# Kernel tuning notes

Measured on AMD Instinct MI355X. Metric: run time of the kernel, lower is better.

Reference implementation:

```python
"""Two layers of a hybrid bidirectional encoder trunk applied to two request groups with shared weights.
Inputs: x_prompt (BATCH, SEQ, D_MODEL), x_sample (DEC_BATCH, DEC_SEQ, D_MODEL), per-layer weights stacked on a
leading DEPTH axis, one shared T5 relative-position bias table (N_BUCKETS, DIFF_HEADS + DIL_HEADS).
Outputs: (y_prompt (BATCH, SEQ, D_MODEL), y_sample (DEC_BATCH, DEC_SEQ, D_MODEL)).
Layer: x += 1/2 SwiGLU(rms(x)); x += W_out[concat(shortconv | diff-attn | dilated-attn)](rms(x)); x += 1/2 SwiGLU(rms(x)); x = rms(x).
"""
import math
import jax, jax.numpy as jnp
from jax import lax


D_MODEL = 1024
BATCH = 1
SEQ = 16384
DEPTH = 2
DEC_BATCH = 2
DEC_SEQ = 16384

HEAD_DIM = 64
CONV_CH = 384
CONV_WIDTH = 3
DIFF_HEADS = 4
DIFF_QK_DIM = 32
DIFF_V_DIM = 2 * DIFF_QK_DIM
DIL_HEADS = 6
DIL_PAIRS = ((128, 1), (512, 4), (2048, 16))
DIL_HALF = 64
N_BUCKETS = 32
MAX_DISTANCE = 1024
D_FF = 2816
Q_BLOCK = 128
EPS = 1e-6
MIX_WIDTH = CONV_CH + DIFF_HEADS * DIFF_V_DIM + DIL_HEADS * HEAD_DIM
W_CONV = 3 * CONV_CH
W_DIFF_QK = DIFF_HEADS * 2 * DIFF_QK_DIM
W_DIFF_V = DIFF_HEADS * DIFF_V_DIM
W_DIL = DIL_HEADS * HEAD_DIM
IN_WIDTH = W_CONV + 2 * W_DIFF_QK + W_DIFF_V + 3 * W_DIL
SPLITS = (CONV_CH, 2 * CONV_CH, W_CONV,
          W_CONV + W_DIFF_QK, W_CONV + 2 * W_DIFF_QK, W_CONV + 2 * W_DIFF_QK + W_DIFF_V,
          W_CONV + 2 * W_DIFF_QK + W_DIFF_V + W_DIL, W_CONV + 2 * W_DIFF_QK + W_DIFF_V + 2 * W_DIL)


def rms_norm(x, g):
    xf = x.astype(jnp.float32)
    y = xf * lax.rsqrt(jnp.mean(xf * xf, axis=-1, keepdims=True) + EPS)
    return (y * g.astype(jnp.float32)).astype(x.dtype)


def rel_bucket(rel):
    """T5 bidirectional bucket of rel = key_pos - query_pos (int32)."""
    nb = N_BUCKETS // 2
    max_exact = nb // 2
    ret = jnp.where(rel > 0, nb, 0)
    n = jnp.abs(rel)
    nf = jnp.maximum(n, 1).astype(jnp.float32)
    large = max_exact + (jnp.log(nf / max_exact) / math.log(MAX_DISTANCE / max_exact)
                         * (nb - max_exact)).astype(jnp.int32)
    large = jnp.minimum(large, nb - 1)
    return ret + jnp.where(n < max_exact, n, large)


def swiglu(h, w_gu, w_down):
    g, u = jnp.split(h @ w_gu, 2, axis=-1)
    return (jax.nn.silu(g) * u) @ w_down


def short_conv(u, w):
    """Centred depthwise width-3 convolution over positions. u: (B,S,C), w: (3,C)."""
    c = u.shape[-1]
    return lax.conv_general_dilated(u, w[:, None, :].astype(u.dtype), window_strides=(1,),
                                    padding=((CONV_WIDTH // 2, CONV_WIDTH // 2),),
                                    dimension_numbers=('NWC', 'WIO', 'NWC'), feature_group_count=c)


def diff_attention(q, k, v, bias_tab, lam, lam_init, sub_g):
    """q,k: (B,S,H,2,dq) normalised+scaled; v: (B,S,H,dv); bias_tab: (N_BUCKETS,H)."""
    b, s_len, h, _, dq = q.shape
    dv = v.shape[-1]
    nblk = s_len // Q_BLOCK
    qb = q.reshape(b, nblk, Q_BLOCK, h, 2, dq).swapaxes(0, 1)
    kpos = jnp.arange(s_len)

    def block(args):
        qblk, i = args
        qpos = i * Q_BLOCK + jnp.arange(Q_BLOCK)
        bias = bias_tab[rel_bucket(kpos[None, :] - qpos[:, None])].astype(jnp.float32)
        s = jnp.einsum('bqhcd,bkhcd->bchqk', qblk, k).astype(jnp.float32) \
            + jnp.transpose(bias, (2, 0, 1))[None, None]
        p = jax.nn.softmax(s, axis=-1)
        w = p[:, 0] - lam * p[:, 1]
        return jnp.einsum('bhqk,bkhd->bqhd', w.astype(v.dtype), v)

    out = lax.map(block, (qb, jnp.arange(nblk)))
    out = out.swapaxes(0, 1).reshape(b, s_len, h, dv)
    out = rms_norm(out, sub_g) * (1.0 - lam_init)
    return out.reshape(b, s_len, h * dv)


def dilated_attention(q, k, v, bias_tab):
    """q,k,v: (B,S,H,d); each (window,dilation) branch gathers keys at offsets dilation*m, |m|<=DIL_HALF;
    branch outputs merged with weights proportional to their softmax denominators."""
    b, s_len, h, d = q.shape
    nblk = s_len // Q_BLOCK
    m = jnp.arange(-DIL_HALF, DIL_HALF + 1)
    offs = [m * r for (_, r) in DIL_PAIRS]
    biases = [bias_tab[rel_bucket(o)].T.astype(jnp.float32) for o in offs]
    qb = q.reshape(b, nblk, Q_BLOCK, h, d).swapaxes(0, 1)

    def block(args):
        qblk, i = args
        qpos = i * Q_BLOCK + jnp.arange(Q_BLOCK)
        outs, lses = [], []
        for off, bias in zip(offs, biases):
            idx = qpos[:, None] + off[None, :]
            valid = (idx >= 0) & (idx < s_len)
            idx = jnp.clip(idx, 0, s_len - 1)
            kg = k[:, idx]
            vg = v[:, idx]
            s = jnp.einsum('bqhd,bqjhd->bhqj', qblk, kg).astype(jnp.float32) + bias[None, :, None, :]
            s = jnp.where(valid[None, None], s, -jnp.inf)
            lse = jax.nn.logsumexp(s, axis=-1, keepdims=True)
            p = jnp.exp(s - lse)
            outs.append(jnp.einsum('bhqj,bqjhd->bqhd', p.astype(v.dtype), vg).astype(jnp.float32))
            lses.append(lse[..., 0])
        alpha = jax.nn.softmax(jnp.stack(lses), axis=0)
        alpha = jnp.swapaxes(alpha, 2, 3)[..., None]
        return jnp.sum(alpha * jnp.stack(outs), axis=0).astype(v.dtype)

    out = lax.map(block, (qb, jnp.arange(nblk)))
    return out.swapaxes(0, 1).reshape(b, s_len, h * d)


def trunk(x, p):
    b, s_len, _ = x.shape
    for l in range(DEPTH):
        lam_init = 0.8 - 0.6 * math.exp(-0.3 * l)
        x = x + 0.5 * swiglu(rms_norm(x, p['ffn1_norm'][l]), p['ffn1_w_gu'][l], p['ffn1_w_down'][l])
        h = rms_norm(x, p['mix_norm'][l])
        proj = h @ p['w_in'][l]
        (u, bg, cg, dq, dk, dv, lq, lk, lv) = jnp.split(proj, SPLITS, axis=-1)
        y_a = bg * short_conv(cg * u, p['conv_w'][l])
        dq = rms_norm(dq.reshape(b, s_len, DIFF_HEADS, 2, DIFF_QK_DIM), p['diff_q_norm'][l]) * (DIFF_QK_DIM ** -0.5)
        dk = rms_norm(dk.reshape(b, s_len, DIFF_HEADS, 2, DIFF_QK_DIM), p['diff_k_norm'][l])
        dv = dv.reshape(b, s_len, DIFF_HEADS, DIFF_V_DIM)
        lq1 = p['lambda_q1'][l].astype(jnp.float32)
        lk1 = p['lambda_k1'][l].astype(jnp.float32)
        lq2 = p['lambda_q2'][l].astype(jnp.float32)
        lk2 = p['lambda_k2'][l].astype(jnp.float32)
        lam = jnp.exp(jnp.sum(lq1 * lk1)) - jnp.exp(jnp.sum(lq2 * lk2)) + lam_init
        y_b = diff_attention(dq, dk, dv, p['rel_bias'][:, :DIFF_HEADS], lam, lam_init, p['diff_sub_norm'][l])
        lq = rms_norm(lq.reshape(b, s_len, DIL_HEADS, HEAD_DIM), p['dil_q_norm'][l]) * (HEAD_DIM ** -0.5)
        lk = rms_norm(lk.reshape(b, s_len, DIL_HEADS, HEAD_DIM), p['dil_k_norm'][l])
        lv = lv.reshape(b, s_len, DIL_HEADS, HEAD_DIM)
        y_c = dilated_attention(lq, lk, lv, p['rel_bias'][:, DIFF_HEADS:])
        x = x + jnp.concatenate([y_a, y_b.astype(x.dtype), y_c], axis=-1) @ p['w_out'][l]
        x = x + 0.5 * swiglu(rms_norm(x, p['ffn2_norm'][l]), p['ffn2_w_gu'][l], p['ffn2_w_down'][l])
        x = rms_norm(x, p['final_norm'][l])
    return x


def setup_inputs(seed: int = 0) -> dict:
    key = jax.random.key(seed)
    ks = jax.random.split(key, 24)
    f32 = jnp.float32

    def nrm(k, shape, scale):
        return jax.random.normal(k, shape, f32) * scale

    def gain(k, shape):
        return 1.0 + 0.02 * jax.random.normal(k, shape, f32)

    return {
        'x_prompt': nrm(ks[0], (BATCH, SEQ, D_MODEL), 1.0),
        'x_sample': nrm(ks[1], (DEC_BATCH, DEC_SEQ, D_MODEL), 1.0),
        'ffn1_norm': gain(ks[2], (DEPTH, D_MODEL)),
        'ffn1_w_gu': nrm(ks[3], (DEPTH, D_MODEL, 2 * D_FF), D_MODEL ** -0.5),
        'ffn1_w_down': nrm(ks[4], (DEPTH, D_FF, D_MODEL), D_FF ** -0.5),
        'mix_norm': gain(ks[5], (DEPTH, D_MODEL)),
        'w_in': nrm(ks[6], (DEPTH, D_MODEL, IN_WIDTH), D_MODEL ** -0.5),
        'conv_w': nrm(ks[7], (DEPTH, CONV_WIDTH, CONV_CH), CONV_WIDTH ** -0.5),
        'diff_q_norm': gain(ks[8], (DEPTH, DIFF_QK_DIM)),
        'diff_k_norm': gain(ks[9], (DEPTH, DIFF_QK_DIM)),
        'lambda_q1': nrm(ks[10], (DEPTH, DIFF_QK_DIM), 0.1),
        'lambda_k1': nrm(ks[11], (DEPTH, DIFF_QK_DIM), 0.1),
        'lambda_q2': nrm(ks[12], (DEPTH, DIFF_QK_DIM), 0.1),
        'lambda_k2': nrm(ks[13], (DEPTH, DIFF_QK_DIM), 0.1),
        'diff_sub_norm': gain(ks[14], (DEPTH, DIFF_V_DIM)),
        'dil_q_norm': gain(ks[15], (DEPTH, HEAD_DIM)),
        'dil_k_norm': gain(ks[16], (DEPTH, HEAD_DIM)),
        'w_out': nrm(ks[17], (DEPTH, MIX_WIDTH, D_MODEL), MIX_WIDTH ** -0.5),
        'ffn2_norm': gain(ks[18], (DEPTH, D_MODEL)),
        'ffn2_w_gu': nrm(ks[19], (DEPTH, D_MODEL, 2 * D_FF), D_MODEL ** -0.5),
        'ffn2_w_down': nrm(ks[20], (DEPTH, D_FF, D_MODEL), D_FF ** -0.5),
        'final_norm': gain(ks[21], (DEPTH, D_MODEL)),
        'rel_bias': nrm(ks[22], (N_BUCKETS, DIFF_HEADS + DIL_HEADS), 0.2),
    }


def reference(x_prompt, x_sample, ffn1_norm, ffn1_w_gu, ffn1_w_down, mix_norm, w_in, conv_w,
              diff_q_norm, diff_k_norm, lambda_q1, lambda_k1, lambda_q2, lambda_k2, diff_sub_norm,
              dil_q_norm, dil_k_norm, w_out, ffn2_norm, ffn2_w_gu, ffn2_w_down, final_norm, rel_bias):
    p = dict(ffn1_norm=ffn1_norm, ffn1_w_gu=ffn1_w_gu, ffn1_w_down=ffn1_w_down, mix_norm=mix_norm,
             w_in=w_in, conv_w=conv_w, diff_q_norm=diff_q_norm, diff_k_norm=diff_k_norm,
             lambda_q1=lambda_q1, lambda_k1=lambda_k1, lambda_q2=lambda_q2, lambda_k2=lambda_k2,
             diff_sub_norm=diff_sub_norm, dil_q_norm=dil_q_norm, dil_k_norm=dil_k_norm, w_out=w_out,
             ffn2_norm=ffn2_norm, ffn2_w_gu=ffn2_w_gu, ffn2_w_down=ffn2_w_down, final_norm=final_norm,
             rel_bias=rel_bias)
    y_prompt = trunk(x_prompt, p)
    y_sample = trunk(x_sample, p)
    return (y_prompt, y_sample)
```

## Files before the change

### kernel.hip

```cpp
#include <hip/hip_runtime.h>
#include <hip/hip_cooperative_groups.h>
#include <cstdio>
#include <cstdint>
namespace cg = cooperative_groups;

#define LAS __attribute__((address_space(3)))
#define GAS __attribute__((address_space(1)))
typedef unsigned short bf16_t;
typedef short bf16x8 __attribute__((ext_vector_type(8)));
typedef short s16x4 __attribute__((ext_vector_type(4)));
typedef float f32x4 __attribute__((ext_vector_type(4)));
typedef float f32x16 __attribute__((ext_vector_type(16)));
typedef unsigned u32x4 __attribute__((ext_vector_type(4)));
typedef unsigned u32x2 __attribute__((ext_vector_type(2)));

constexpr int SEQ = 16384, NSEQ = 3, M = NSEQ * SEQ, D = 1024, FF = 2816, NIN = 3072, DEPTH = 2;
constexpr float EPS = 1e-6f, LOG2E = 1.4426950408889634f;
constexpr int PC_BG = 0, PC_DQ = 384, PC_LQ = 640, PC_U = 1024, PC_CG = 1408, PC_DK = 1792, PC_DV = 2048, PC_LK = 2304, PC_LV = 2688;
constexpr size_t WO_GU1 = 0, WO_D1 = 5767168, WO_IN = 8650752, WO_OUT = 11796480, WO_GU2 = 12845056, WO_D2 = 18612224, W_LAYER = 21495808;
constexpr size_t MiB = 1u << 20;
constexpr size_t WS_SS1 = 0;
constexpr size_t WS_CTL = 1 * MiB, CTL_BYTES = 65536;
constexpr size_t WS_PAR = 768 * 1024;
constexpr int P_CONV = 0, P_DQN = 2304, P_DKN = 2368, P_LQ1 = 2432, P_LK1 = 2496, P_LQ2 = 2560, P_LK2 = 2624, P_SUBN = 2688, P_LQN = 2816, P_LKN = 2944, P_FIN = 3072, P_RB = 5120;
constexpr size_t WS_W = 2 * MiB, WS_XB = 84 * MiB, WS_R = 180 * MiB, WS_SSP2 = 468 * MiB, WS_SSP3 = 472 * MiB, WS_SSPA = 476 * MiB, WS_SSPB = 480 * MiB, WS_END = 484 * MiB;
constexpr int LDS_BYTES = 136192, LDS_BAR_OFF = 135168;
constexpr int TDIFF_OFF = 65536, TDIFF_STRIDE = 1472, TDIL_OFF = TDIFF_OFF + 4 * TDIFF_STRIDE * 4, TDIL_STRIDE = 1792, MISC_OFF = TDIL_OFF + 6 * TDIL_STRIDE * 4;
constexpr int DOFF = 720;

typedef float f32x2_t __attribute__((ext_vector_type(2))); typedef __bf16 bf16x2_t __attribute__((ext_vector_type(2)));
__device__ __forceinline__ unsigned cvt_pk_bf16(float lo, float hi) { f32x2_t v = {lo, hi}; bf16x2_t b = __builtin_convertvector(v, bf16x2_t); return __builtin_bit_cast(unsigned, b); }
__device__ __forceinline__ float bf2f(unsigned short b) { return __uint_as_float(((unsigned)b) << 16); }
__device__ __forceinline__ float wave_sum(float v) {
#pragma unroll
    for (int o = 1; o < 64; o <<= 1) v += __shfl_xor(v, o);
    return v;
}
__device__ __forceinline__ float wave_max(float v) {
#pragma unroll
    for (int o = 1; o < 64; o <<= 1) v = fmaxf(v, __shfl_xor(v, o));
    return v;
}

namespace pg8 {
constexpr int BM = 256, BK = 64, HALF = 128, HTB = HALF * BK * 2, STAGE_BYTES = 8 * HTB, NXCD = 8, WGM = 8;
__host__ __device__ __forceinline__ int lds_byte(int r, int c) { const int st = (r >> 4) * 2 + (c >> 5), rr = r & 15, cc = c & 31, ob = rr * 64 + cc * 2; return st * 1024 + (ob ^ (((ob >> 9) & 1) << 5)); }
__host__ __device__ __forceinline__ void stage_rc(int b, int& R, int& C) { const int st = b / 1024, sb = b % 1024, swz = sb ^ (((sb >> 9) & 1) << 5); R = (st >> 1) * 16 + swz / 64; C = (st & 1) * 32 + (swz % 64) / 2; }
__host__ __device__ __forceinline__ int perm32(int rho) { const int n = rho >> 4, i = rho & 15; return 8 * (i >> 2) + 4 * n + (i & 3); }

struct Unit { int pm, pn; };
struct Gemm { const bf16_t* A; const bf16_t* Bt; int M, N, K, lda; };

struct StaticOrder {
    int nM, nN, nwg, G, c;
    __device__ void init(int M_, int N_, int G_, int c_) { nM = M_ / BM; nN = N_ / BM; nwg = nM * nN; G = G_; c = c_; }
    __device__ bool next(int i, Unit& u) const {
        const long L = (long)i * G + c; if (L >= nwg) return false;
        int wgid = (int)L; { const int q = nwg / NXCD, r = nwg % NXCD, xcd = wgid % NXCD, off = wgid / NXCD; wgid = (xcd < r ? xcd * (q + 1) : r * (q + 1) + (xcd - r) * q) + off; }
        const int nig = WGM * nN, gid = wgid / nig, fm = gid * WGM, gsz = (nM - fm) < WGM ? (nM - fm) : WGM;
        u.pm = fm + ((wgid % nig) % gsz); u.pn = (wgid % nig) / gsz; return true;
    }
};


template <int NP> __device__ __forceinline__ float row_ss(const float* ss, int row) {
    if (NP == 1) return ss[row];
    const f32x4* p = (const f32x4*)(ss + (size_t)row * 16);
    const f32x4 a = p[0], b = p[1], c = p[2], d = p[3];
    return ((a[0] + a[1]) + (a[2] + a[3])) + ((b[0] + b[1]) + (b[2] + b[3])) + ((c[0] + c[1]) + (c[2] + c[3])) + ((d[0] + d[1]) + (d[2] + d[3]));
}
template <int NP> struct EpiSwiGLU {
    bf16_t* H; const float* ss; const float* ssb;
    __device__ __forceinline__ void operator()(const f32x4 (&acc)[2][2][4][2], const Unit& u, int wr, int wc, int fr, int fq) const {
        const int row0 = u.pm * BM + wr * 64 + fr, col0 = u.pn * 128 + wc * 32 + 8 * fq;
#pragma unroll
        for (int ai = 0; ai < 2; ++ai)
#pragma unroll
            for (int m = 0; m < 4; ++m) {
                const int row = row0 + ai * HALF + m * 16;
                float rs;
                if (NP == 32) { const float r0 = __builtin_amdgcn_rsqf(row_ss<16>(ss, row) * (1.0f / 1024.0f) + EPS); rs = r0 * __builtin_amdgcn_rsqf(r0 * r0 * row_ss<16>(ssb, row) * (1.0f / 1024.0f) + EPS); }
                else rs = __builtin_amdgcn_rsqf(row_ss<(NP == 32 ? 16 : NP)>(ss, row) * (1.0f / 1024.0f) + EPS);
                float h[8];
#pragma unroll
                for (int n = 0; n < 2; ++n)
#pragma unroll
                    for (int i = 0; i < 4; ++i) {
                        const float g = acc[ai][0][m][n][i] * rs, uu = acc[ai][1][m][n][i] * rs;
                        const float e = __builtin_amdgcn_exp2f(-g * LOG2E);
                        h[n * 4 + i] = g * __builtin_amdgcn_rcpf(1.0f + e) * uu;
                    }
                u32x4 w; w.x = cvt_pk_bf16(h[0], h[1]); w.y = cvt_pk_bf16(h[2], h[3]); w.z = cvt_pk_bf16(h[4], h[5]); w.w = cvt_pk_bf16(h[6], h[7]);
                *(u32x4*)(H + (size_t)row * FF + col0) = w;
                asm volatile("" ::: "memory");
            }
    }
};

template <int MODE> struct EpiResid {
    bf16_t* xb; float* ss; float alpha; float* ss2; const float* ssin; const float* gf;
    __device__ __forceinline__ void operator()(const f32x4 (&acc)[2][2][4][2], const Unit& u, int wr, int wc, int fr, int fq) const {
        const int row0 = u.pm * BM + wr * 64 + fr, col0 = u.pn * BM + wc * 32 + 8 * fq;
        f32x4 gfa[2], gfb[2];
        if (MODE >= 2) {
#pragma unroll
            for (int bj = 0; bj < 2; ++bj) { gfa[bj] = *(const GAS f32x4*)(gf + col0 + bj * HALF); gfb[bj] = *(const GAS f32x4*)(gf + col0 + bj * HALF + 4); }
        }
#pragma unroll
        for (int ai = 0; ai < 2; ++ai)
#pragma unroll
            for (int m = 0; m < 4; ++m) {
                const int row = row0 + ai * HALF + m * 16;
                bf16_t* xr = xb + (size_t)row * D + col0;
                float sq = 0.f, sqb = 0.f, rin = 1.f;
                if (MODE == 3) rin = __builtin_amdgcn_rsqf(row_ss<16>(ssin, row) * (1.0f / 1024.0f) + EPS);
#pragma unroll
                for (int bj = 0; bj < 2; ++bj) {
                    const u32x4 o = *(const GAS u32x4*)(xr + bj * HALF);
                    f32x4 a = {__uint_as_float(o.x << 16), __uint_as_float(o.x & 0xffff0000u), __uint_as_float(o.y << 16), __uint_as_float(o.y & 0xffff0000u)};
                    f32x4 b = {__uint_as_float(o.z << 16), __uint_as_float(o.z & 0xffff0000u), __uint_as_float(o.w << 16), __uint_as_float(o.w & 0xffff0000u)};
                    if (MODE == 3) { a = a * rin * gfa[bj]; b = b * rin * gfb[bj]; }
                    a = a + acc[ai][bj][m][0] * alpha; b = b + acc[ai][bj][m][1] * alpha;
                    if (MODE >= 1) sq += (a[0] * a[0] + a[1] * a[1]) + (a[2] * a[2] + a[3] * a[3]) + (b[0] * b[0] + b[1] * b[1]) + (b[2] * b[2] + b[3] * b[3]);
                    if (MODE == 2) { const f32x4 ag = a * gfa[bj], bg = b * gfb[bj];
                        sqb += (ag[0] * ag[0] + ag[1] * ag[1]) + (ag[2] * ag[2] + ag[3] * ag[3]) + (bg[0] * bg[0] + bg[1] * bg[1]) + (bg[2] * bg[2] + bg[3] * bg[3]); }
                    u32x4 w; w.x = cvt_pk_bf16(a[0], a[1]); w.y = cvt_pk_bf16(a[2], a[3]); w.z = cvt_pk_bf16(b[0], b[1]); w.w = cvt_pk_bf16(b[2], b[3]);
                    *(GAS u32x4*)(xr + bj * HALF) = w;
                }
                if (MODE >= 1) { sq += __shfl_xor(sq, 16); sq += __shfl_xor(sq, 32); if (fq == 0) ss[(size_t)row * 16 + u.pn * 4 + wc] = sq; }
                if (MODE == 2) { sqb += __shfl_xor(sqb, 16); sqb += __shfl_xor(sqb, 32); if (fq == 0) ss2[(size_t)row * 16 + u.pn * 4 + wc] = sqb; }
                if (m & 1) asm volatile("" ::: "memory");
            }
    }
};

struct EpiWin {
    bf16_t* P; const float* ss; const float *dqn, *dkn, *lqn, *lkn;
    __device__ __forceinline__ void operator()(const f32x4 (&acc)[2][2][4][2], const Unit& u, int wr, int wc, int fr, int fq) const {
        const int g64 = 4 * u.pn + wc;
        const int row0 = u.pm * BM + wr * 64 + fr, col0 = 64 * g64 + 8 * fq;
        int type = 0; const float* gn = dqn; float sc = 1.f;
        if (g64 >= 6 && g64 < 10) { type = 1; gn = dqn; sc = 0.17677669529663687f * LOG2E; }
        else if (g64 >= 28 && g64 < 32) { type = 1; gn = dkn; sc = 1.f; }
        else if (g64 >= 10 && g64 < 16) { type = 2; gn = lqn; sc = 0.125f * LOG2E; }
        else if (g64 >= 36 && g64 < 42) { type = 2; gn = lkn; sc = 1.f; }
        float gv[2][8];
#pragma unroll
        for (int bj = 0; bj < 2; ++bj)
#pragma unroll
            for (int i = 0; i < 8; ++i) gv[bj][i] = (type == 0) ? 1.f : gn[(type == 2 ? 32 * bj : 0) + 8 * fq + i] * sc;
#pragma unroll
        for (int ai = 0; ai < 2; ++ai)
#pragma unroll
            for (int m = 0; m < 4; ++m) {
                const int row = row0 + ai * HALF + m * 16;
                const float rs = __builtin_amdgcn_rsqf(row_ss<16>(ss, row) * (1.0f / 1024.0f) + EPS);
                float v[2][8]; float q[2];
#pragma unroll
                for (int bj = 0; bj < 2; ++bj) { q[bj] = 0.f;
#pragma unroll
                    for (int n = 0; n < 2; ++n)
#pragma unroll
                        for (int i = 0; i < 4; ++i) { const float t = acc[ai][bj][m][n][i] * rs; v[bj][n * 4 + i] = t; q[bj] += t * t; } }
                if (type != 0) {
                    q[0] += __shfl_xor(q[0], 16); q[0] += __shfl_xor(q[0], 32);
                    q[1] += __shfl_xor(q[1], 16); q[1] += __shfl_xor(q[1], 32);
                    float n0, n1;
                    if (type == 1) { n0 = __builtin_amdgcn_rsqf(q[0] * (1.0f / 32.0f) + EPS); n1 = __builtin_amdgcn_rsqf(q[1] * (1.0f / 32.0f) + EPS); }
                    else { n0 = n1 = __builtin_amdgcn_rsqf((q[0] + q[1]) * (1.0f / 64.0f) + EPS); }
#pragma unroll
                    for (int i = 0; i < 8; ++i) { v[0][i] *= n0 * gv[0][i]; v[1][i] *= n1 * gv[1][i]; }
                }
#pragma unroll
                for (int bj = 0; bj < 2; ++bj) {
                    u32x4 w; w.x = cvt_pk_bf16(v[bj][0], v[bj][1]); w.y = cvt_pk_bf16(v[bj][2], v[bj][3]); w.z = cvt_pk_bf16(v[bj][4], v[bj][5]); w.w = cvt_pk_bf16(v[bj][6], v[bj][7]);
                    *(u32x4*)(P + (size_t)row * NIN + col0 + 32 * bj) = w;
                }
                asm volatile("" ::: "memory");
            }
    }
};

template <class Epi>
__device__ __forceinline__ void gemm_phase(LAS unsigned char* lds, const Gemm g, const StaticOrder& S, const Epi& E) {
    int tid_ = threadIdx.x; asm volatile("" : "+v"(tid_));
    const int tid = tid_, wid = __builtin_amdgcn_readfirstlane(tid >> 6), lane = tid & 63, wr = wid >> 2, wc = wid & 3, fr = lane & 15, fq = lane >> 4;
    const int K = g.K, nt = K / BK, lda = g.lda;
    unsigned voffA[2], voffB[2];
#pragma unroll
    for (int i = 0; i < 2; ++i) { int R, C; stage_rc(tid * 16 + i * 8192, R, C); const int Rb = (R & ~31) + perm32(R & 31);
        voffA[i] = (unsigned)(R * lda + C) * 2u; voffB[i] = (unsigned)(Rb * K + C) * 2u; }
    const unsigned kstep = (unsigned)(BK * 2);
    const unsigned hstepA = (unsigned)(HALF * lda * 2), hstepB = (unsigned)(HALF * K * 2);
    const size_t tstepA = 2 * (size_t)hstepA, tstepB = 2 * (size_t)hstepB;
    const unsigned ldsw = (unsigned)wid * 1024u;
    const int aoff = lds_byte(wr * 64 + fr, fq * 8), boff = lds_byte(wc * 32 + fr, fq * 8);
#define PG8_SA(b, h) (((b) * 2 + (h)) * HTB)
#define PG8_SB(b, h) ((4 + (b) * 2 + (h)) * HTB)
#define PG8_STAGE(bufoff, gbase, voff) do { _Pragma("unroll") for (int _i = 0; _i < 2; ++_i) \
        __builtin_amdgcn_global_load_lds((const unsigned*)((const char*)(gbase) + (voff)[_i]), (LAS unsigned*)(lds + (bufoff) + ldsw + _i * 8192), 16, 0, 0); } while (0)
#define PG8_LDA(dst, b, h) do { _Pragma("unroll") for (int m = 0; m < 4; ++m) _Pragma("unroll") for (int k = 0; k < 2; ++k) dst[m][k] = *(const LAS bf16x8*)(lds + PG8_SA(b, h) + aoff + m * 2048 + k * 1024); } while (0)
#define PG8_LDB(dst, b, h) do { _Pragma("unroll") for (int n = 0; n < 2; ++n) _Pragma("unroll") for (int k = 0; k < 2; ++k) dst[n][k] = *(const LAS bf16x8*)(lds + PG8_SB(b, h) + boff + n * 2048 + k * 1024); } while (0)
#define PG8_MMA(ai, bj, At, Bt) do { __builtin_amdgcn_s_setprio(1); _Pragma("unroll") for (int m = 0; m < 4; ++m) _Pragma("unroll") for (int n = 0; n < 2; ++n) _Pragma("unroll") for (int k = 0; k < 2; ++k) \
        acc[ai][bj][m][n] = __builtin_amdgcn_mfma_f32_16x16x32_bf16(Bt[n][k], At[m][k], acc[ai][bj][m][n], 0, 0, 0); __builtin_amdgcn_s_setprio(0); } while (0)
#define PG8_WAIT_V(n) asm volatile("s_waitcnt vmcnt(" #n ")" ::: "memory")
#define PG8_WAIT_L(n) asm volatile("s_waitcnt lgkmcnt(" #n ")" ::: "memory")
#define PG8_BAR __builtin_amdgcn_s_barrier()
#define PG8_SCHED __builtin_amdgcn_sched_barrier(0)
    Unit cur, nxt; int ui = 0;
// ... 36 lines not shown
        if (!has_next) break;
#pragma unroll
        for (int a = 0; a < 2; ++a)
#pragma unroll
            for (int b = 0; b < 2; ++b)
#pragma unroll
                for (int m = 0; m < 4; ++m)
#pragma unroll
                    for (int n = 0; n < 2; ++n) acc[a][b][m][n] = (f32x4){0.f, 0.f, 0.f, 0.f};
        cur = nxt; cA = nA; cB = nB; ++ui;
        if (wr == 1) PG8_BAR;
    }
    PG8_WAIT_V(0);
    PG8_BAR;
#undef PG8_SA
#undef PG8_SB
#undef PG8_STAGE
#undef PG8_LDA
#undef PG8_LDB
#undef PG8_MMA
#undef PG8_WAIT_V
#undef PG8_WAIT_L
#undef PG8_BAR
#undef PG8_SCHED
}
}

__device__ __forceinline__ int map_gu(int nb) { const int r = nb * 32, pn = r >> 8, t = r & 255, bj = t >> 7; return bj * 88 + 4 * pn + ((t & 127) >> 5); }
__device__ __forceinline__ int map_win(int nb) {
    const int r = nb * 32, pn = r >> 8, t = r & 255, bj = t >> 7, wc = (t & 127) >> 5, p = 8 * pn + 2 * wc + bj;
    if (p < 12) return 12 + p; if (p < 20) return 36 + (p - 12); if (p < 32) return 60 + (p - 20); if (p < 44) return p - 32; if (p < 56) return 24 + (p - 44);
    if (p < 64) return 44 + (p - 56); if (p < 72) return 52 + (p - 64); return p;
}
__device__ __forceinline__ void wt_item(const float* W, int K, int N, const float* gain, const float* gain2, bf16_t* WT, int kb, int nb, int sg, LAS float* scr, int lane) {
    const int k0 = 64 * kb;
    f32x4 wv[8];
#pragma unroll
    for (int i = 0; i < 8; ++i) wv[i] = *(const GAS f32x4*)(W + (size_t)(k0 + 8 * i + (lane >> 3)) * N + 32 * sg + 4 * (lane & 7));
#pragma unroll
    for (int i = 0; i < 8; ++i) { const int kk = 8 * i + (lane >> 3); const float g = (gain ? gain[k0 + kk] : 1.f) * (gain2 ? gain2[k0 + kk] : 1.f); LAS float* d = scr + kk * 33 + 4 * (lane & 7);
        d[0] = wv[i][0] * g; d[1] = wv[i][1] * g; d[2] = wv[i][2] * g; d[3] = wv[i][3] * g; }
    asm volatile("s_waitcnt lgkmcnt(0)" ::: "memory");
    const int c = lane & 7;
#pragma unroll
    for (int j = 0; j < 4; ++j) { const int n = (lane >> 3) + 8 * j; const LAS float* s = scr + (8 * c) * 33 + n;
        u32x4 o; o.x = cvt_pk_bf16(s[0 * 33], s[1 * 33]); o.y = cvt_pk_bf16(s[2 * 33], s[3 * 33]); o.z = cvt_pk_bf16(s[4 * 33], s[5 * 33]); o.w = cvt_pk_bf16(s[6 * 33], s[7 * 33]);
        *(u32x4*)(WT + (size_t)(32 * nb + n) * K + k0 + 8 * c) = o; }
    asm volatile("s_waitcnt lgkmcnt(0)" ::: "memory");
}

struct Args { const float* in[23]; float* out; unsigned char* ws; };

__device__ __forceinline__ void weights_phase(const Args& a, LAS unsigned char* lds, int gw, int NGW, int wave, int lane) {
    LAS float* scr = (LAS float*)(lds + wave * 8704);
    bf16_t* Wb = (bf16_t*)(a.ws + WS_W);
    constexpr int I_GU = 16 * 176, I_D = 44 * 32, I_IN = 16 * 96, I_OUT = 16 * 32;
    constexpr int PER_LAYER = 2 * I_GU + 2 * I_D + I_IN + I_OUT;
    for (int it = gw; it < DEPTH * PER_LAYER; it += NGW) {
        const int l = it / PER_LAYER; int r = it - l * PER_LAYER;
        bf16_t* wl = Wb + (size_t)l * W_LAYER;
        if (r < I_GU) { const int kb = r / 176, nb = r % 176; wt_item(a.in[3] + (size_t)l * D * 2 * FF, D, 2 * FF, a.in[2] + l * D, l > 0 ? a.in[21] + (l - 1) * D : nullptr, wl + WO_GU1, kb, nb, map_gu(nb), scr, lane); continue; } r -= I_GU;
        if (r < I_D) { const int kb = r / 32, nb = r % 32; wt_item(a.in[4] + (size_t)l * FF * D, FF, D, nullptr, nullptr, wl + WO_D1, kb, nb, nb, scr, lane); continue; } r -= I_D;
        if (r < I_IN) { const int kb = r / 96, nb = r % 96; wt_item(a.in[6] + (size_t)l * D * NIN, D, NIN, a.in[5] + l * D, nullptr, wl + WO_IN, kb, nb, map_win(nb), scr, lane); continue; } r -= I_IN;
        if (r < I_OUT) { const int kb = r / 32, nb = r % 32; wt_item(a.in[17] + (size_t)l * D * D, D, D, nullptr, nullptr, wl + WO_OUT, kb, nb, nb, scr, lane); continue; } r -= I_OUT;
        if (r < I_GU) { const int kb = r / 176, nb = r % 176; wt_item(a.in[19] + (size_t)l * D * 2 * FF, D, 2 * FF, a.in[18] + l * D, nullptr, wl + WO_GU2, kb, nb, map_gu(nb), scr, lane); continue; } r -= I_GU;
        { const int kb = r / 32, nb = r % 32; wt_item(a.in[20] + (size_t)l * FF * D, FF, D, nullptr, nullptr, wl + WO_D2, kb, nb, nb, scr, lane); }
    }
}

template <bool FIRST>
__device__ __forceinline__ void norm_phase(const float* xp, const float* xs, float* out, unsigned char* ws, int mode, const float* gain, int gw, int NGW, int lane) {
    asm volatile("" : "+v"(lane));
    bf16_t* xb = (bf16_t*)(ws + WS_XB);
    float* ss1 = (float*)(ws + WS_SS1);
    for (int m = gw; m < M; m += NGW) {
        f32x4 v[4]; float s = 0.f;
        if (FIRST) {
            const float* src = (m < SEQ ? xp + (size_t)m * D : xs + (size_t)(m - SEQ) * D);
#pragma unroll
            for (int j = 0; j < 4; ++j) v[j] = *((const GAS f32x4*)src + lane + 64 * j);
        } else {
#pragma unroll
            for (int j = 0; j < 4; ++j) { const u32x2 w = *((const GAS u32x2*)(xb + (size_t)m * D) + lane + 64 * j);
                v[j] = (f32x4){__uint_as_float(w.x << 16), __uint_as_float(w.x & 0xffff0000u), __uint_as_float(w.y << 16), __uint_as_float(w.y & 0xffff0000u)}; }
        }
#pragma unroll
        for (int j = 0; j < 4; ++j) s += (v[j][0] * v[j][0] + v[j][1] * v[j][1]) + (v[j][2] * v[j][2] + v[j][3] * v[j][3]);
        s = wave_sum(s);
        if (!FIRST) {
            const float rs = __builtin_amdgcn_rsqf(s * (1.0f / 1024.0f) + EPS); float s2 = 0.f;
#pragma unroll
            for (int j = 0; j < 4; ++j) { const f32x4 gg = *((const GAS f32x4*)gain + lane + 64 * j); v[j] = v[j] * rs * gg; s2 += (v[j][0] * v[j][0] + v[j][1] * v[j][1]) + (v[j][2] * v[j][2] + v[j][3] * v[j][3]); }
            s = wave_sum(s2);
        }
        if (mode == 2) {
#pragma unroll
            for (int j = 0; j < 4; ++j) *((GAS f32x4*)(out + (size_t)m * D) + lane + 64 * j) = v[j];
        } else {
#pragma unroll
// ... 330 lines not shown
        }
    }
    __syncthreads();
}
__global__ void __launch_bounds__(512) mk_fwd(Args a) {
    extern __shared__ __attribute__((aligned(16))) unsigned char lds_raw[];
    LAS unsigned char* lds = (LAS unsigned char*)lds_raw;
    cg::grid_group grid = cg::this_grid();
    if (threadIdx.x < 16) ((LAS unsigned*)(lds + LDS_BAR_OFF))[threadIdx.x] = 0u;
    __syncthreads();
    (void)xcd_barrier_post((unsigned*)(a.ws + WS_CTL), (volatile LAS unsigned*)(lds + LDS_BAR_OFF));
    grid.sync();
#define GRID_SYNC() do { unsigned char* w_ = wsb; asm volatile("" : "+s"(w_)); XcdBarrier b_; b_.bar = (unsigned*)(w_ + WS_CTL); b_.x = xb_xcc_id(); \
        b_.st = (volatile LAS unsigned*)(lds + LDS_BAR_OFF); xcd_barrier(b_); } while (0)
    unsigned char* wsb = a.ws;
    const int tid = threadIdx.x, lane = tid & 63, wave = __builtin_amdgcn_readfirstlane(tid >> 6);
    const int G = gridDim.x, gw = blockIdx.x * 8 + wave, NGW = G * 8;
    weights_phase(a, lds, gw, NGW, wave, lane);
    norm_phase<true>(a.in[0], a.in[1], a.out, a.ws, 0, nullptr, gw, NGW, lane);
    if (blockIdx.x == 0) {
        float* pw = (float*)(a.ws + WS_PAR);
#define CPY(off, src, n) for (int i = tid; i < (n); i += 512) pw[(off) + i] = (src)[i]
        CPY(P_CONV, a.in[7], 2304); CPY(P_DQN, a.in[8], 64); CPY(P_DKN, a.in[9], 64); CPY(P_LQ1, a.in[10], 64); CPY(P_LK1, a.in[11], 64); CPY(P_LQ2, a.in[12], 64); CPY(P_LK2, a.in[13], 64);
        CPY(P_SUBN, a.in[14], 128); CPY(P_LQN, a.in[15], 128); CPY(P_LKN, a.in[16], 128); CPY(P_FIN, a.in[21], 2048); CPY(P_RB, a.in[22], 320);
#undef CPY
    }
    unsigned char* ws = a.ws; float* xout = a.out;
    GRID_SYNC();
    asm volatile("" : "+s"(ws), "+s"(xout));
#define PHASE_PTRS() unsigned char* w = ws; asm volatile("" : "+s"(w)); bf16_t* Wb = (bf16_t*)(w + WS_W); bf16_t* xb = (bf16_t*)(w + WS_XB); bf16_t* R = (bf16_t*)(w + WS_R); \
        float* ss1 = (float*)(w + WS_SS1); float* ss2 = (float*)(w + WS_SSP2); float* ss3 = (float*)(w + WS_SSP3); const float* par = (const float*)(w + WS_PAR); \
        const bf16_t* wl = Wb + (size_t)l * W_LAYER; pg8::StaticOrder S; (void)xb; (void)R; (void)ss1; (void)ss2; (void)ss3; (void)par; (void)wl
#define LAYER(LL) do { constexpr int l = (LL); \
        { PHASE_PTRS(); pg8::Gemm g{xb, wl + WO_GU1, M, 2 * FF, D, D}; S.init(M, 2 * FF, G, blockIdx.x); \
          if constexpr (l == 0) { pg8::EpiSwiGLU<1> E{R, ss1, nullptr}; pg8::gemm_phase(lds, g, S, E); } \
          else { pg8::EpiSwiGLU<32> E{R, (const float*)(w + WS_SSPA), (const float*)(w + WS_SSPB)}; pg8::gemm_phase(lds, g, S, E); } } \
        GRID_SYNC(); \
        { PHASE_PTRS(); pg8::Gemm g{R, wl + WO_D1, M, D, FF, FF}; S.init(M, D, G, blockIdx.x); \
          if constexpr (l == 0) { pg8::EpiResid<1> E{xb, ss2, 0.5f, nullptr, nullptr, nullptr}; pg8::gemm_phase(lds, g, S, E); } \
          else { pg8::EpiResid<3> E{xb, ss2, 0.5f, nullptr, (const float*)(w + WS_SSPA), par + P_FIN + (l - 1) * D}; pg8::gemm_phase(lds, g, S, E); } } \
        GRID_SYNC(); \
        { PHASE_PTRS(); pg8::Gemm g{xb, wl + WO_IN, M, NIN, D, D}; S.init(M, NIN, G, blockIdx.x); \
          pg8::EpiWin E{R, ss2, par + P_DQN + l * 32, par + P_DKN + l * 32, par + P_LQN + l * 64, par + P_LKN + l * 64}; pg8::gemm_phase(lds, g, S, E); } \
        GRID_SYNC(); \
        { unsigned char* w = ws; asm volatile("" : "+s"(w)); attn_phase(w, l, lds, G); } \
        GRID_SYNC(); \
        { PHASE_PTRS(); pg8::Gemm g{R, wl + WO_OUT, M, D, D, NIN}; S.init(M, D, G, blockIdx.x); pg8::EpiResid<1> E{xb, ss3, 1.0f, nullptr, nullptr, nullptr}; pg8::gemm_phase(lds, g, S, E); } \
        GRID_SYNC(); \
        { PHASE_PTRS(); pg8::Gemm g{xb, wl + WO_GU2, M, 2 * FF, D, D}; S.init(M, 2 * FF, G, blockIdx.x); pg8::EpiSwiGLU<16> E{R, ss3, nullptr}; pg8::gemm_phase(lds, g, S, E); } \
        GRID_SYNC(); \
        { PHASE_PTRS(); pg8::Gemm g{R, wl + WO_D2, M, D, FF, FF}; S.init(M, D, G, blockIdx.x); \
          if constexpr (l + 1 < DEPTH) { pg8::EpiResid<2> E{xb, (float*)(w + WS_SSPA), 0.5f, (float*)(w + WS_SSPB), nullptr, par + P_FIN + l * D}; pg8::gemm_phase(lds, g, S, E); } \
          else { pg8::EpiResid<0> E{xb, ss3, 0.5f, nullptr, nullptr, nullptr}; pg8::gemm_phase(lds, g, S, E); } } \
        GRID_SYNC(); \
        if constexpr (l + 1 == DEPTH) { PHASE_PTRS(); norm_phase<false>(nullptr, nullptr, xout, w, 2, par + P_FIN + l * D, gw, NGW, lane); }     \
    } while (0)
    LAYER(0);
    LAYER(1);
#undef LAYER
}

extern "C" void kernel_launch(void* const* d_in, const int* in_sizes, int n_in, void* d_out, int out_size, void* d_ws, size_t ws_size, hipStream_t stream) {
    static int grid = 0;
    if (grid == 0) {
        if (n_in != 23 || out_size != M * D || ws_size < WS_END) { fprintf(stderr, "kernel_launch: unexpected shapes (n_in %d out %d ws %zu)\n", n_in, out_size, ws_size); grid = -1; return; }
        int dev = 0, cus = 0, per_cu = 0;
        hipGetDevice(&dev);
        hipDeviceGetAttribute(&cus, hipDeviceAttributeMultiprocessorCount, dev);
        hipFuncSetAttribute((const void*)mk_fwd, hipFuncAttributeMaxDynamicSharedMemorySize, LDS_BYTES);
        hipOccupancyMaxActiveBlocksPerMultiprocessor(&per_cu, (const void*)mk_fwd, 512, LDS_BYTES);
        if (per_cu < 1) per_cu = 1;
        grid = cus * per_cu;
    }
    if (grid < 0) return;
    if (hipMemsetAsync((char*)d_ws + WS_CTL, 0, CTL_BYTES, stream) != hipSuccess) { fprintf(stderr, "memset of control words failed\n"); return; }
    Args a{};
    for (int i = 0; i < 23; ++i) a.in[i] = (const float*)d_in[i];
    a.out = (float*)d_out; a.ws = (unsigned char*)d_ws;
    void* args[] = {&a};
    hipError_t e = hipLaunchCooperativeKernel((const void*)mk_fwd, dim3(grid), dim3(512), args, LDS_BYTES, stream);
    if (e != hipSuccess) fprintf(stderr, "cooperative launch failed: %s (grid %d)\n", hipGetErrorString(e), grid);
}
```

Measured before the change: 7.947 ms.

## Unfuse inter-layer final norm into separate norm phase; simplify epilogues and batch row loads

Removes the fused cross-layer final-norm path, where the FFN2 down epilogue wrote two partial sum-of-squares buffers and the next layer's GEMM epilogues applied the deferred norm and folded the gain into weights. It replaces this with an explicit norm_phase after every layer plus an extra grid sync. It also hoists the per-row norm reads into a cooperative load across lanes and prefetches the residual rows before updating them. The design is simpler but adds a full pass over activations and a grid barrier between layers.

```diff
diff --git a/kernel.hip b/kernel.hip
--- a/kernel.hip
+++ b/kernel.hip
@@ -23,7 +23,7 @@
 constexpr size_t WS_CTL = 1 * MiB, CTL_BYTES = 65536;
 constexpr size_t WS_PAR = 768 * 1024;
 constexpr int P_CONV = 0, P_DQN = 2304, P_DKN = 2368, P_LQ1 = 2432, P_LK1 = 2496, P_LQ2 = 2560, P_LK2 = 2624, P_SUBN = 2688, P_LQN = 2816, P_LKN = 2944, P_FIN = 3072, P_RB = 5120;
-constexpr size_t WS_W = 2 * MiB, WS_XB = 84 * MiB, WS_R = 180 * MiB, WS_SSP2 = 468 * MiB, WS_SSP3 = 472 * MiB, WS_SSPA = 476 * MiB, WS_SSPB = 480 * MiB, WS_END = 484 * MiB;
+constexpr size_t WS_W = 2 * MiB, WS_XB = 84 * MiB, WS_R = 180 * MiB, WS_SSP2 = 468 * MiB, WS_SSP3 = 472 * MiB, WS_END = 476 * MiB;
 constexpr int LDS_BYTES = 136192, LDS_BAR_OFF = 135168;
 constexpr int TDIFF_OFF = 65536, TDIFF_STRIDE = 1472, TDIL_OFF = TDIFF_OFF + 4 * TDIFF_STRIDE * 4, TDIL_STRIDE = 1792, MISC_OFF = TDIL_OFF + 6 * TDIL_STRIDE * 4;
 constexpr int DOFF = 720;
@@ -69,18 +69,27 @@
     const f32x4 a = p[0], b = p[1], c = p[2], d = p[3];
     return ((a[0] + a[1]) + (a[2] + a[3])) + ((b[0] + b[1]) + (b[2] + b[3])) + ((c[0] + c[1]) + (c[2] + c[3])) + ((d[0] + d[1]) + (d[2] + d[3]));
 }
+__device__ __forceinline__ float row_ss16_coop(const float* ss, int row, int fq) {
+    const f32x4 a = *(const GAS f32x4*)(ss + (size_t)row * 16 + 4 * fq);
+    float s = (a[0] + a[1]) + (a[2] + a[3]);
+    s += __shfl_xor(s, 16); s += __shfl_xor(s, 32);
+    return s;
+}
 template <int NP> struct EpiSwiGLU {
-    bf16_t* H; const float* ss; const float* ssb;
+    bf16_t* H; const float* ss;
     __device__ __forceinline__ void operator()(const f32x4 (&acc)[2][2][4][2], const Unit& u, int wr, int wc, int fr, int fq) const {
         const int row0 = u.pm * BM + wr * 64 + fr, col0 = u.pn * 128 + wc * 32 + 8 * fq;
+        float rsv[8];
+#pragma unroll
+        for (int i = 0; i < 8; ++i) rsv[i] = (NP == 16) ? row_ss16_coop(ss, row0 + (i >> 2) * HALF + (i & 3) * 16, fq) : row_ss<1>(ss, row0 + (i >> 2) * HALF + (i & 3) * 16);
+#pragma unroll
+        for (int i = 0; i < 8; ++i) rsv[i] = __builtin_amdgcn_rsqf(rsv[i] * (1.0f / 1024.0f) + EPS);
 #pragma unroll
         for (int ai = 0; ai < 2; ++ai)
 #pragma unroll
             for (int m = 0; m < 4; ++m) {
                 const int row = row0 + ai * HALF + m * 16;
-                float rs;
-                if (NP == 32) { const float r0 = __builtin_amdgcn_rsqf(row_ss<16>(ss, row) * (1.0f / 1024.0f) + EPS); rs = r0 * __builtin_amdgcn_rsqf(r0 * r0 * row_ss<16>(ssb, row) * (1.0f / 1024.0f) + EPS); }
-                else rs = __builtin_amdgcn_rsqf(row_ss<(NP == 32 ? 16 : NP)>(ss, row) * (1.0f / 1024.0f) + EPS);
+                const float rs = rsv[ai * 4 + m];
                 float h[8];
 #pragma unroll
                 for (int n = 0; n < 2; ++n)
@@ -91,46 +100,42 @@
                         h[n * 4 + i] = g * __builtin_amdgcn_rcpf(1.0f + e) * uu;
                     }
                 u32x4 w; w.x = cvt_pk_bf16(h[0], h[1]); w.y = cvt_pk_bf16(h[2], h[3]); w.z = cvt_pk_bf16(h[4], h[5]); w.w = cvt_pk_bf16(h[6], h[7]);
-                *(u32x4*)(H + (size_t)row * FF + col0) = w;
+                *(GAS u32x4*)(H + (size_t)row * FF + col0) = w;
                 asm volatile("" ::: "memory");
             }
     }
 };
 
-template <int MODE> struct EpiResid {
-    bf16_t* xb; float* ss; float alpha; float* ss2; const float* ssin; const float* gf;
+template <bool WRITE_SS> struct EpiResid {
+    bf16_t* xb; float* ss; float alpha;
     __device__ __forceinline__ void operator()(const f32x4 (&acc)[2][2][4][2], const Unit& u, int wr, int wc, int fr, int fq) const {
         const int row0 = u.pm * BM + wr * 64 + fr, col0 = u.pn * BM + wc * 32 + 8 * fq;
-        f32x4 gfa[2], gfb[2];
-        if (MODE >= 2) {
-#pragma unroll
-            for (int bj = 0; bj < 2; ++bj) { gfa[bj] = *(const GAS f32x4*)(gf + col0 + bj * HALF); gfb[bj] = *(const GAS f32x4*)(gf + col0 + bj * HALF + 4); }
-        }
-#pragma unroll
-        for (int ai = 0; ai < 2; ++ai)
+#pragma unroll
+        for (int ai = 0; ai < 2; ++ai) {
+            u32x4 old[4][2];
+#pragma unroll
+            for (int i = 0; i < 4; ++i)
+#pragma unroll
+                for (int bj = 0; bj < 2; ++bj) old[i][bj] = *(const GAS u32x4*)(xb + (size_t)(row0 + ai * HALF + i * 16) * D + col0 + bj * HALF);
 #pragma unroll
             for (int m = 0; m < 4; ++m) {
                 const int row = row0 + ai * HALF + m * 16;
                 bf16_t* xr = xb + (size_t)row * D + col0;
-                float sq = 0.f, sqb = 0.f, rin = 1.f;
-                if (MODE == 3) rin = __builtin_amdgcn_rsqf(row_ss<16>(ssin, row) * (1.0f / 1024.0f) + EPS);
+                float sq = 0.f;
 #pragma unroll
                 for (int bj = 0; bj < 2; ++bj) {
-                    const u32x4 o = *(const GAS u32x4*)(xr + bj * HALF);
+                    const u32x4 o = old[m][bj];
                     f32x4 a = {__uint_as_float(o.x << 16), __uint_as_float(o.x & 0xffff0000u), __uint_as_float(o.y << 16), __uint_as_float(o.y & 0xffff0000u)};
                     f32x4 b = {__uint_as_float(o.z << 16), __uint_as_float(o.z & 0xffff0000u), __uint_as_float(o.w << 16), __uint_as_float(o.w & 0xffff0000u)};
-                    if (MODE == 3) { a = a * rin * gfa[bj]; b = b * rin * gfb[bj]; }
                     a = a + acc[ai][bj][m][0] * alpha; b = b + acc[ai][bj][m][1] * alpha;
-                    if (MODE >= 1) sq += (a[0] * a[0] + a[1] * a[1]) + (a[2] * a[2] + a[3] * a[3]) + (b[0] * b[0] + b[1] * b[1]) + (b[2] * b[2] + b[3] * b[3]);
-                    if (MODE == 2) { const f32x4 ag = a * gfa[bj], bg = b * gfb[bj];
-                        sqb += (ag[0] * ag[0] + ag[1] * ag[1]) + (ag[2] * ag[2] + ag[3] * ag[3]) + (bg[0] * bg[0] + bg[1] * bg[1]) + (bg[2] * bg[2] + bg[3] * bg[3]); }
+                    if (WRITE_SS) sq += (a[0] * a[0] + a[1] * a[1]) + (a[2] * a[2] + a[3] * a[3]) + (b[0] * b[0] + b[1] * b[1]) + (b[2] * b[2] + b[3] * b[3]);
                     u32x4 w; w.x = cvt_pk_bf16(a[0], a[1]); w.y = cvt_pk_bf16(a[2], a[3]); w.z = cvt_pk_bf16(b[0], b[1]); w.w = cvt_pk_bf16(b[2], b[3]);
                     *(GAS u32x4*)(xr + bj * HALF) = w;
                 }
-                if (MODE >= 1) { sq += __shfl_xor(sq, 16); sq += __shfl_xor(sq, 32); if (fq == 0) ss[(size_t)row * 16 + u.pn * 4 + wc] = sq; }
-                if (MODE == 2) { sqb += __shfl_xor(sqb, 16); sqb += __shfl_xor(sqb, 32); if (fq == 0) ss2[(size_t)row * 16 + u.pn * 4 + wc] = sqb; }
-                if (m & 1) asm volatile("" ::: "memory");
+                if (WRITE_SS) { sq += __shfl_xor(sq, 16); sq += __shfl_xor(sq, 32); if (fq == 0) ss[(size_t)row * 16 + u.pn * 4 + wc] = sq; }
             }
+            asm volatile("" ::: "memory");
+        }
     }
 };
 
@@ -149,12 +154,17 @@
         for (int bj = 0; bj < 2; ++bj)
 #pragma unroll
             for (int i = 0; i < 8; ++i) gv[bj][i] = (type == 0) ? 1.f : gn[(type == 2 ? 32 * bj : 0) + 8 * fq + i] * sc;
+        float rsv[8];
+#pragma unroll
+        for (int i = 0; i < 8; ++i) rsv[i] = row_ss16_coop(ss, row0 + (i >> 2) * HALF + (i & 3) * 16, fq);
+#pragma unroll
+        for (int i = 0; i < 8; ++i) rsv[i] = __builtin_amdgcn_rsqf(rsv[i] * (1.0f / 1024.0f) + EPS);
 #pragma unroll
         for (int ai = 0; ai < 2; ++ai)
 #pragma unroll
             for (int m = 0; m < 4; ++m) {
                 const int row = row0 + ai * HALF + m * 16;
-                const float rs = __builtin_amdgcn_rsqf(row_ss<16>(ss, row) * (1.0f / 1024.0f) + EPS);
+                const float rs = rsv[ai * 4 + m];
                 float v[2][8]; float q[2];
 #pragma unroll
                 for (int bj = 0; bj < 2; ++bj) { q[bj] = 0.f;
@@ -174,7 +184,7 @@
 #pragma unroll
                 for (int bj = 0; bj < 2; ++bj) {
                     u32x4 w; w.x = cvt_pk_bf16(v[bj][0], v[bj][1]); w.y = cvt_pk_bf16(v[bj][2], v[bj][3]); w.z = cvt_pk_bf16(v[bj][4], v[bj][5]); w.w = cvt_pk_bf16(v[bj][6], v[bj][7]);
-                    *(u32x4*)(P + (size_t)row * NIN + col0 + 32 * bj) = w;
+                    *(GAS u32x4*)(P + (size_t)row * NIN + col0 + 32 * bj) = w;
                 }
                 asm volatile("" ::: "memory");
             }
@@ -277,13 +287,13 @@
     if (p < 12) return 12 + p; if (p < 20) return 36 + (p - 12); if (p < 32) return 60 + (p - 20); if (p < 44) return p - 32; if (p < 56) return 24 + (p - 44);
     if (p < 64) return 44 + (p - 56); if (p < 72) return 52 + (p - 64); return p;
 }
-__device__ __forceinline__ void wt_item(const float* W, int K, int N, const float* gain, const float* gain2, bf16_t* WT, int kb, int nb, int sg, LAS float* scr, int lane) {
+__device__ __forceinline__ void wt_item(const float* W, int K, int N, const float* gain, bf16_t* WT, int kb, int nb, int sg, LAS float* scr, int lane) {
     const int k0 = 64 * kb;
     f32x4 wv[8];
 #pragma unroll
     for (int i = 0; i < 8; ++i) wv[i] = *(const GAS f32x4*)(W + (size_t)(k0 + 8 * i + (lane >> 3)) * N + 32 * sg + 4 * (lane & 7));
 #pragma unroll
-    for (int i = 0; i < 8; ++i) { const int kk = 8 * i + (lane >> 3); const float g = (gain ? gain[k0 + kk] : 1.f) * (gain2 ? gain2[k0 + kk] : 1.f); LAS float* d = scr + kk * 33 + 4 * (lane & 7);
+    for (int i = 0; i < 8; ++i) { const int kk = 8 * i + (lane >> 3); const float g = gain ? gain[k0 + kk] : 1.f; LAS float* d = scr + kk * 33 + 4 * (lane & 7);
         d[0] = wv[i][0] * g; d[1] = wv[i][1] * g; d[2] = wv[i][2] * g; d[3] = wv[i][3] * g; }
     asm volatile("s_waitcnt lgkmcnt(0)" ::: "memory");
     const int c = lane & 7;
@@ -304,12 +314,12 @@
     for (int it = gw; it < DEPTH * PER_LAYER; it += NGW) {
         const int l = it / PER_LAYER; int r = it - l * PER_LAYER;
         bf16_t* wl = Wb + (size_t)l * W_LAYER;
-        if (r < I_GU) { const int kb = r / 176, nb = r % 176; wt_item(a.in[3] + (size_t)l * D * 2 * FF, D, 2 * FF, a.in[2] + l * D, l > 0 ? a.in[21] + (l - 1) * D : nullptr, wl + WO_GU1, kb, nb, map_gu(nb), scr, lane); continue; } r -= I_GU;
-        if (r < I_D) { const int kb = r / 32, nb = r % 32; wt_item(a.in[4] + (size_t)l * FF * D, FF, D, nullptr, nullptr, wl + WO_D1, kb, nb, nb, scr, lane); continue; } r -= I_D;
-        if (r < I_IN) { const int kb = r / 96, nb = r % 96; wt_item(a.in[6] + (size_t)l * D * NIN, D, NIN, a.in[5] + l * D, nullptr, wl + WO_IN, kb, nb, map_win(nb), scr, lane); continue; } r -= I_IN;
-        if (r < I_OUT) { const int kb = r / 32, nb = r % 32; wt_item(a.in[17] + (size_t)l * D * D, D, D, nullptr, nullptr, wl + WO_OUT, kb, nb, nb, scr, lane); continue; } r -= I_OUT;
-        if (r < I_GU) { const int kb = r / 176, nb = r % 176; wt_item(a.in[19] + (size_t)l * D * 2 * FF, D, 2 * FF, a.in[18] + l * D, nullptr, wl + WO_GU2, kb, nb, map_gu(nb), scr, lane); continue; } r -= I_GU;
-        { const int kb = r / 32, nb = r % 32; wt_item(a.in[20] + (size_t)l * FF * D, FF, D, nullptr, nullptr, wl + WO_D2, kb, nb, nb, scr, lane); }
+        if (r < I_GU) { const int kb = r / 176, nb = r % 176; wt_item(a.in[3] + (size_t)l * D * 2 * FF, D, 2 * FF, a.in[2] + l * D, wl + WO_GU1, kb, nb, map_gu(nb), scr, lane); continue; } r -= I_GU;
+        if (r < I_D) { const int kb = r / 32, nb = r % 32; wt_item(a.in[4] + (size_t)l * FF * D, FF, D, nullptr, wl + WO_D1, kb, nb, nb, scr, lane); continue; } r -= I_D;
+        if (r < I_IN) { const int kb = r / 96, nb = r % 96; wt_item(a.in[6] + (size_t)l * D * NIN, D, NIN, a.in[5] + l * D, wl + WO_IN, kb, nb, map_win(nb), scr, lane); continue; } r -= I_IN;
+        if (r < I_OUT) { const int kb = r / 32, nb = r % 32; wt_item(a.in[17] + (size_t)l * D * D, D, D, nullptr, wl + WO_OUT, kb, nb, nb, scr, lane); continue; } r -= I_OUT;
+        if (r < I_GU) { const int kb = r / 176, nb = r % 176; wt_item(a.in[19] + (size_t)l * D * 2 * FF, D, 2 * FF, a.in[18] + l * D, wl + WO_GU2, kb, nb, map_gu(nb), scr, lane); continue; } r -= I_GU;
+        { const int kb = r / 32, nb = r % 32; wt_item(a.in[20] + (size_t)l * FF * D, FF, D, nullptr, wl + WO_D2, kb, nb, nb, scr, lane); }
     }
 }
 
@@ -706,28 +716,23 @@
         float* ss1 = (float*)(w + WS_SS1); float* ss2 = (float*)(w + WS_SSP2); float* ss3 = (float*)(w + WS_SSP3); const float* par = (const float*)(w + WS_PAR); \
         const bf16_t* wl = Wb + (size_t)l * W_LAYER; pg8::StaticOrder S; (void)xb; (void)R; (void)ss1; (void)ss2; (void)ss3; (void)par; (void)wl
 #define LAYER(LL) do { constexpr int l = (LL); \
-        { PHASE_PTRS(); pg8::Gemm g{xb, wl + WO_GU1, M, 2 * FF, D, D}; S.init(M, 2 * FF, G, blockIdx.x); \
-          if constexpr (l == 0) { pg8::EpiSwiGLU<1> E{R, ss1, nullptr}; pg8::gemm_phase(lds, g, S, E); } \
-          else { pg8::EpiSwiGLU<32> E{R, (const float*)(w + WS_SSPA), (const float*)(w + WS_SSPB)}; pg8::gemm_phase(lds, g, S, E); } } \
+        { PHASE_PTRS(); pg8::Gemm g{xb, wl + WO_GU1, M, 2 * FF, D, D}; S.init(M, 2 * FF, G, blockIdx.x); pg8::EpiSwiGLU<1> E{R, ss1}; pg8::gemm_phase(lds, g, S, E); } \
         GRID_SYNC(); \
-        { PHASE_PTRS(); pg8::Gemm g{R, wl + WO_D1, M, D, FF, FF}; S.init(M, D, G, blockIdx.x); \
-          if constexpr (l == 0) { pg8::EpiResid<1> E{xb, ss2, 0.5f, nullptr, nullptr, nullptr}; pg8::gemm_phase(lds, g, S, E); } \
-          else { pg8::EpiResid<3> E{xb, ss2, 0.5f, nullptr, (const float*)(w + WS_SSPA), par + P_FIN + (l - 1) * D}; pg8::gemm_phase(lds, g, S, E); } } \
+        { PHASE_PTRS(); pg8::Gemm g{R, wl + WO_D1, M, D, FF, FF}; S.init(M, D, G, blockIdx.x); pg8::EpiResid<true> E{xb, ss2, 0.5f}; pg8::gemm_phase(lds, g, S, E); } \
         GRID_SYNC(); \
         { PHASE_PTRS(); pg8::Gemm g{xb, wl + WO_IN, M, NIN, D, D}; S.init(M, NIN, G, blockIdx.x); \
           pg8::EpiWin E{R, ss2, par + P_DQN + l * 32, par + P_DKN + l * 32, par + P_LQN + l * 64, par + P_LKN + l * 64}; pg8::gemm_phase(lds, g, S, E); } \
         GRID_SYNC(); \
         { unsigned char* w = ws; asm volatile("" : "+s"(w)); attn_phase(w, l, lds, G); } \
         GRID_SYNC(); \
-        { PHASE_PTRS(); pg8::Gemm g{R, wl + WO_OUT, M, D, D, NIN}; S.init(M, D, G, blockIdx.x); pg8::EpiResid<1> E{xb, ss3, 1.0f, nullptr, nullptr, nullptr}; pg8::gemm_phase(lds, g, S, E); } \
+        { PHASE_PTRS(); pg8::Gemm g{R, wl + WO_OUT, M, D, D, NIN}; S.init(M, D, G, blockIdx.x); pg8::EpiResid<true> E{xb, ss3, 1.0f}; pg8::gemm_phase(lds, g, S, E); } \
         GRID_SYNC(); \
-        { PHASE_PTRS(); pg8::Gemm g{xb, wl + WO_GU2, M, 2 * FF, D, D}; S.init(M, 2 * FF, G, blockIdx.x); pg8::EpiSwiGLU<16> E{R, ss3, nullptr}; pg8::gemm_phase(lds, g, S, E); } \
+        { PHASE_PTRS(); pg8::Gemm g{xb, wl + WO_GU2, M, 2 * FF, D, D}; S.init(M, 2 * FF, G, blockIdx.x); pg8::EpiSwiGLU<16> E{R, ss3}; pg8::gemm_phase(lds, g, S, E); } \
         GRID_SYNC(); \
-        { PHASE_PTRS(); pg8::Gemm g{R, wl + WO_D2, M, D, FF, FF}; S.init(M, D, G, blockIdx.x); \
-          if constexpr (l + 1 < DEPTH) { pg8::EpiResid<2> E{xb, (float*)(w + WS_SSPA), 0.5f, (float*)(w + WS_SSPB), nullptr, par + P_FIN + l * D}; pg8::gemm_phase(lds, g, S, E); } \
-          else { pg8::EpiResid<0> E{xb, ss3, 0.5f, nullptr, nullptr, nullptr}; pg8::gemm_phase(lds, g, S, E); } } \
+        { PHASE_PTRS(); pg8::Gemm g{R, wl + WO_D2, M, D, FF, FF}; S.init(M, D, G, blockIdx.x); pg8::EpiResid<false> E{xb, ss3, 0.5f}; pg8::gemm_phase(lds, g, S, E); } \
         GRID_SYNC(); \
-        if constexpr (l + 1 == DEPTH) { PHASE_PTRS(); norm_phase<false>(nullptr, nullptr, xout, w, 2, par + P_FIN + l * D, gw, NGW, lane); }     \
+        { PHASE_PTRS(); norm_phase<false>(nullptr, nullptr, xout, w, l + 1 < DEPTH ? 1 : 2, par + P_FIN + l * D, gw, NGW, lane); } \
+        if (l + 1 < DEPTH) GRID_SYNC(); \
     } while (0)
     LAYER(0);
     LAYER(1);
```

Measured after the change: 7.745 ms. 2.5% less time.
